# Kernel tuning notes

Measured on AMD Instinct MI355X. Metric: run time of the kernel, lower is better.

Reference implementation:

```python
import jax, jax.numpy as jnp
from jax import lax


D_MODEL = 1024
BATCH = 8
SEQ = 4096
DEPTH = 2

CTX_LEN = 256
GRID_W = 64
N_BRANCH = 4
BR_W = D_MODEL // N_BRANCH
HEAD_DIM = 64
HEADS = BR_W // HEAD_DIM
N_PARTS = 12
P_IN = N_PARTS * BR_W
CHUNK = 64
GLA_LR = 16
GLA_NORMALIZER = 16.0
RWKV_DECAY_LR = 64
RWKV_A_LR = 64
RWKV_G_LR = 160
D_FF = 2816
ROPE_BASE = 10000.0
EPS = 1e-6


def _rmsnorm(x, g):
    xf = x.astype(jnp.float32)
    y = xf * lax.rsqrt(jnp.mean(xf * xf, axis=-1, keepdims=True) + EPS)
    return y.astype(x.dtype) * g


def _head_norm(o, g, center):
    of = o.astype(jnp.float32)
    if center:
        of = of - jnp.mean(of, axis=-1, keepdims=True)
    of = of * lax.rsqrt(jnp.mean(of * of, axis=-1, keepdims=True) + EPS)
    B, T, H, d = o.shape
    return of.reshape(B, T, H * d) * g


def _heads(x):
    B, T, _ = x.shape
    return x.reshape(B, T, HEADS, HEAD_DIM).transpose(0, 2, 1, 3)


def _unheads(x):
    return x.transpose(0, 2, 1, 3)


def _to_chunks(x):
    B, H, T, d = x.shape
    return x.reshape(B, H, T // CHUNK, CHUNK, d).transpose(2, 0, 1, 3, 4)


def _from_chunks(x):
    N, B, H, C, d = x.shape
    return x.transpose(1, 2, 0, 3, 4).reshape(B, H, N * C, d)


def _neighbours(x):
    xp = jnp.pad(x, ((0, 0), (1, 1), (0, 0)))
    return xp[:, :-2], xp[:, 2:]


def _dwconv3(x, w):
    prev, nxt = _neighbours(x)
    return prev * w[0] + x * w[1] + nxt * w[2]


def _axial_rope(T):
    rows = T // GRID_W
    row = jnp.repeat(jnp.arange(rows, dtype=jnp.float32), GRID_W)
    col = jnp.tile(jnp.arange(GRID_W, dtype=jnp.float32), rows)
    n_freq = HEAD_DIM // 4
    inv = ROPE_BASE ** (-jnp.arange(n_freq, dtype=jnp.float32) / n_freq)
    ang = jnp.concatenate([row[:, None] * inv, col[:, None] * inv], axis=-1)
    return jnp.cos(ang), jnp.sin(ang)


def _rope(x, cos, sin):
    half = x.shape[-1] // 2
    x1, x2 = x[..., :half], x[..., half:]
    return jnp.concatenate([x1 * cos - x2 * sin, x1 * sin + x2 * cos], axis=-1)


def _gla_scan(q, k, v, log_a, s0, reverse):
    if s0 is None:
        s0 = jnp.zeros(q.shape[:2] + (q.shape[-1], v.shape[-1]), jnp.float32)
    if reverse:
        q, k, v, log_a = (jnp.flip(t, axis=2) for t in (q, k, v, log_a))
    tri = jnp.tril(jnp.ones((CHUNK, CHUNK), dtype=bool))[:, :, None]

    def step(s, inp):
        qc, kc, vc, ac = inp
        b = jnp.cumsum(ac, axis=2)
        diff = b[:, :, :, None, :] - b[:, :, None, :, :]
        decay = jnp.where(tri, jnp.exp(jnp.where(tri, diff, 0.0)), 0.0)
        scores = jnp.einsum('bhid,bhjd,bhijd->bhij', qc, kc, decay)
        o = (jnp.einsum('bhij,bhje->bhie', scores, vc)
             + jnp.einsum('bhid,bhde->bhie', qc * jnp.exp(b), s))
        b_end = b[:, :, -1:, :]
        s = (jnp.swapaxes(jnp.exp(b_end), 2, 3) * s
             + jnp.einsum('bhjd,bhje->bhde', kc * jnp.exp(b_end - b), vc))
        return s, o

    s, o = lax.scan(step, s0, tuple(_to_chunks(t) for t in (q, k, v, log_a)))
    o = _from_chunks(o)
    if reverse:
        o = jnp.flip(o, axis=2)
    return o, s


def _ret_log_decay(direction):
    expo = -5.0 - jnp.arange(HEADS, dtype=jnp.float32)
    if direction == 1:
        expo = expo[::-1]
    return jnp.log1p(-jnp.exp2(expo))


def _ret_scan(q, k, v, log_g, s0, reverse):
    if s0 is None:
        s0 = jnp.zeros(q.shape[:2] + (q.shape[-1], v.shape[-1]), jnp.float32)
    if reverse:
        q, k, v = (jnp.flip(t, axis=2) for t in (q, k, v))
    pos = jnp.arange(CHUNK, dtype=jnp.float32)
    rel = pos[:, None] - pos[None, :]
    tri = rel >= 0
    dmat = jnp.where(tri, jnp.exp(jnp.where(tri, rel, 0.0) * log_g[:, None, None]), 0.0)
    q_dec = jnp.exp((pos + 1.0) * log_g[:, None])[:, :, None]
    k_dec = jnp.exp((CHUNK - 1.0 - pos) * log_g[:, None])[:, :, None]
    c_dec = jnp.exp(CHUNK * log_g)[:, None, None]

    def step(s, inp):
        qc, kc, vc = inp
        scores = jnp.einsum('bhid,bhjd->bhij', qc, kc) * dmat
        o = (jnp.einsum('bhij,bhje->bhie', scores, vc)
             + jnp.einsum('bhid,bhde->bhie', qc * q_dec, s))
        s = c_dec * s + jnp.einsum('bhjd,bhje->bhde', kc * k_dec, vc)
        return s, o

    s, o = lax.scan(step, s0, tuple(_to_chunks(t) for t in (q, k, v)))
    o = _from_chunks(o)
    if reverse:
        o = jnp.flip(o, axis=2)
    return o, s


def _rwkv_scan(r, w, k, v, a, b, s0, reverse):
    if s0 is None:
        B, T, H, d = r.shape
        s0 = jnp.zeros((B, H, d, d), jnp.float32)
    xs = tuple(jnp.moveaxis(t, 1, 0) for t in (r, w, k, v, a, b))
    if reverse:
        xs = tuple(jnp.flip(t, axis=0) for t in xs)

    def step(s, inp):
        rt, wt, kt, vt, at, bt = inp
        sa = jnp.einsum('bhvk,bhk->bhv', s, at)
        s = (s * wt[:, :, None, :] + sa[..., None] * bt[:, :, None, :]
             + vt[..., None] * kt[:, :, None, :])
        return s, jnp.einsum('bhvk,bhk->bhv', s, rt)

    s, ys = lax.scan(step, s0, xs)
    if reverse:
        ys = jnp.flip(ys, axis=0)
    return jnp.moveaxis(ys, 0, 1), s


def _bidir(scan_fn, lat_dirs, ctx_dirs):
    out_l = 0.0
    out_c = 0.0
    for dr in range(2):
        oc, sc = scan_fn(*ctx_dirs[dr], None, dr == 1)
        ol, _ = scan_fn(*lat_dirs[dr], sc, dr == 1)
        out_l = out_l + ol
        out_c = out_c + oc
    return out_l, out_c


def _gla_feats(h, q, k, v, lp):
    f32 = jnp.float32
    q = _heads(q).astype(f32) * HEAD_DIM ** -0.5
    k = _heads(k).astype(f32)
    v = _heads(v).astype(f32)
    dirs = []
    for dr in range(2):
        z = (h @ lp['gla_wa1'][dr]) @ lp['gla_wa2'][dr] + lp['gla_ba'][dr]
        log_a = _heads(jax.nn.log_sigmoid(z.astype(f32)) / GLA_NORMALIZER)
        dirs.append((q, k, v, log_a))
    return dirs


def _ret_feats(q, k, v, rope):
    f32 = jnp.float32
    q = _heads(q).astype(f32)
    k = _heads(k).astype(f32) * HEAD_DIM ** -0.5
    v = _heads(v).astype(f32)
    if rope is not None:
        q = _rope(q, *rope)
        k = _rope(k, *rope)
    return [(q, k, v, _ret_log_decay(dr)) for dr in range(2)]


def _rwkv_feats(h, r, k, v, lp):
    f32 = jnp.float32
    B, T, _ = h.shape
    shp = (B, T, HEADS, HEAD_DIM)
    r, k, v = jnp.split(_dwconv3(jnp.concatenate([r, k, v], axis=-1), lp['rwkv_conv']), 3, axis=-1)
    prev, nxt = _neighbours(h)
    xx = 0.5 * (prev + nxt) - h
    xw = h + xx * lp['rwkv_mu'][0]
    xa = h + xx * lp['rwkv_mu'][1]
    xg = h + xx * lp['rwkv_mu'][2]
    g = jax.nn.sigmoid(xg @ lp['rwkv_g1']) @ lp['rwkv_g2']
    kk = (k * lp['rwkv_kk']).astype(f32).reshape(shp)
    kk = kk * lax.rsqrt(jnp.sum(kk * kk, axis=-1, keepdims=True) + EPS)
    r4 = r.astype(f32).reshape(shp)
    v4 = v.astype(f32).reshape(shp)
    rk = lp['rwkv_rk'].reshape(HEADS, HEAD_DIM)
    dirs = []
    bonus = 0.0
    for dr in range(2):
        w_raw = -jax.nn.softplus(-(lp['rwkv_w0'][dr] + jnp.tanh(xw @ lp['rwkv_w1'][dr]) @ lp['rwkv_w2'][dr])) - 0.5
        decay = jnp.exp(-jnp.exp(w_raw.astype(f32))).reshape(shp)
        a = jax.nn.sigmoid(lp['rwkv_a0'][dr] + (xa @ lp['rwkv_a1'][dr]) @ lp['rwkv_a2'][dr]).astype(f32)
        kd = (k.astype(f32) * (1.0 + (a - 1.0) * lp['rwkv_ka'])).reshape(shp)
        a4 = a.reshape(shp)
        dirs.append((r4, decay, kd, v4, -kk, kk * a4))
        bonus = bonus + jnp.sum(r4 * kd * rk, axis=-1, keepdims=True) * v4
    return dirs, bonus, g


def _fourier(f):
    B, T, _ = f.shape
    fg = f.astype(jnp.float32).reshape(B, T, HEADS, HEAD_DIM)
    return jnp.real(jnp.fft.fft2(fg, axes=(1, 3), norm='ortho')).reshape(B, T, BR_W)


def _branch_outputs(parts, o_gla, o_ret, y_rwkv, bonus, g_rwkv, lp):
    f32 = jnp.float32
    dt = parts[0].dtype
    B, T, _ = parts[0].shape
    gla = _head_norm(_unheads(o_gla), lp['gla_gn'], False) * jax.nn.silu(parts[3].astype(f32))
    ret = _head_norm(_unheads(o_ret), lp['ret_gn'], True) * jax.nn.silu(parts[7].astype(f32))
    rwkv = (_head_norm(y_rwkv, lp['rwkv_gn'], True) + bonus.reshape(B, T, BR_W)) * g_rwkv.astype(f32)
    fnet = _fourier(parts[11])
    return [t.astype(dt) for t in (gla, ret, rwkv, fnet)]


def _merge(h, outs, lp):
    z = 0.0
    for i in range(N_BRANCH):
        gate = jax.nn.sigmoid(h @ lp['w_gate'][i] + lp['b_gate'][i])
        z = z + gate * (outs[i] @ lp['w_br'][i])
    return z @ lp['w_out']


def _hybrid_mixer(h, hc, lp, rope, need_ctx):
    pl = jnp.split(h @ lp['w_in'], N_PARTS, axis=-1)
    pc = jnp.split(hc @ lp['w_in'], N_PARTS, axis=-1)
    o_gla, o_gla_c = _bidir(_gla_scan, _gla_feats(h, pl[0], pl[1], pl[2], lp),
                            _gla_feats(hc, pc[0], pc[1], pc[2], lp))
    o_ret, o_ret_c = _bidir(_ret_scan, _ret_feats(pl[4], pl[5], pl[6], rope),
                            _ret_feats(pc[4], pc[5], pc[6], None))
    rl_dirs, rl_bonus, rl_g = _rwkv_feats(h, pl[8], pl[9], pl[10], lp)
    rc_dirs, rc_bonus, rc_g = _rwkv_feats(hc, pc[8], pc[9], pc[10], lp)
    y_rwkv, y_rwkv_c = _bidir(_rwkv_scan, rl_dirs, rc_dirs)
    y = _merge(h, _branch_outputs(pl, o_gla, o_ret, y_rwkv, rl_bonus, rl_g, lp), lp)
    if not need_ctx:
        return y, None
    yc = _merge(hc, _branch_outputs(pc, o_gla_c, o_ret_c, y_rwkv_c, rc_bonus, rc_g, lp), lp)
    return y, yc


def _conv_ffn(h, lp):
    a, u = jnp.split(h @ lp['ffn_up'], 2, axis=-1)
    a = _dwconv3(a, lp['ffn_conv']) + lp['ffn_conv_b']
    return (jax.nn.silu(a) * u) @ lp['ffn_down']


def _modulation(cvec, w, b):
    return jnp.split(jax.nn.silu(cvec) @ w + b, 6, axis=-1)


def setup_inputs(seed: int = 0) -> dict:
    key = jax.random.key(seed)
    keys = jax.random.split(key, 40)
    L, D, F = DEPTH, D_MODEL, D_FF
# ... rest of the reference not shown
```

## Files before the change

kernel.hip:

```cpp
#include <hip/hip_runtime.h>
#include <hip/hip_cooperative_groups.h>
#include <cstdio>
namespace cg = cooperative_groups;

#ifndef USE_COOP
#define USE_COOP 1
#endif

#define LAS __attribute__((address_space(3)))
typedef unsigned short bf16_t;
typedef short bf16x8 __attribute__((ext_vector_type(8)));
typedef float f32x4 __attribute__((ext_vector_type(4)));
typedef unsigned u32x4 __attribute__((ext_vector_type(4)));
typedef unsigned u32x2 __attribute__((ext_vector_type(2)));

constexpr int DM = 1024, NBATCH = 8, TL = 4096, TC = 256, NLAYER = 2;
constexpr int NHB = 4;
constexpr int RLH = NHB * TL;
constexpr int RCH = NHB * TC;
constexpr int RH = RLH + RCH;
constexpr int N1 = 4352, NMAIN = 2816, NAUX = 1536, K2 = 512, N2 = 1792, DFF = 2816;
constexpr float EPSF = 1e-6f;
constexpr int NWG_SCAN = 192;

constexpr size_t al256(size_t x) { return (x + 255) & ~(size_t)255; }
constexpr size_t WS_W1T = 0;
constexpr size_t WS_WGT = WS_W1T + (size_t)N1 * 1024 * 2;
constexpr size_t WS_W2T = WS_WGT + (size_t)4096 * 1024 * 2;
constexpr size_t WS_WBRT = WS_W2T + (size_t)N2 * K2 * 2;
constexpr size_t WS_WOUTT = WS_WBRT + (size_t)4 * 1024 * 256 * 2;
constexpr size_t WS_WUPT = WS_WOUTT + (size_t)1024 * 1024 * 2;
constexpr size_t WS_WDNT = WS_WUPT + (size_t)5632 * 1024 * 2;
constexpr size_t WS_CMAT = WS_WDNT + (size_t)1024 * 2816 * 2;
constexpr size_t WS_SMAT = WS_CMAT + (size_t)2048 * 2048 * 2;
constexpr size_t WS_MODP = WS_SMAT + (size_t)2048 * 2048 * 2;
constexpr size_t WS_MOD = WS_MODP + (size_t)16 * 2 * 9 * 6144 * 4;
constexpr size_t WS_ROPE = WS_MOD + (size_t)2 * 9 * 6144 * 4;
constexpr size_t WS_XCTX = WS_ROPE + (size_t)4096 * 32 * 2 * 4;
constexpr size_t WS_GR2048 = WS_XCTX + (size_t)2048 * 1024 * 4;
constexpr size_t WS_GC = WS_GR2048 + (size_t)4 * 256 * 4;
constexpr size_t WS_NYQP = WS_GC + (size_t)4 * 256 * 512 * 2;
constexpr size_t WS_ERT = WS_NYQP + (size_t)4 * 32 * 256 * 4;
constexpr size_t WS_OIT = WS_ERT + (size_t)1024 * 2048 * 2;
constexpr size_t WS_FC = WS_OIT + (size_t)1024 * 2048 * 2;
constexpr size_t WS_FS = WS_FC + (size_t)2048 * 1024 * 4;
constexpr size_t WS_HB = WS_FS + (size_t)2048 * 1024 * 4;
constexpr size_t WS_BIG = WS_HB + (size_t)RH * 1024 * 2;
constexpr size_t ARR2 = (size_t)RH * 256 * 2, ARR4 = (size_t)RH * 256 * 4;
constexpr size_t WS_PMAIN = WS_BIG;
constexpr size_t WS_PRE2 = WS_PMAIN + (size_t)RH * NMAIN * 2;
constexpr size_t WS_SCIN = WS_PRE2 + (size_t)RH * N2 * 2;
constexpr size_t WS_PAUX = WS_SCIN;
constexpr size_t WS_A2 = WS_PAUX + (size_t)RH * NAUX * 2;
constexpr size_t WS_RW_R = WS_SCIN, WS_RW_V = WS_RW_R + ARR2, WS_RW_NKK = WS_RW_V + ARR2, WS_RW_B = WS_RW_NKK + ARR2  ,
                 WS_RW_KD = WS_RW_B + 2 * ARR2  , WS_RW_W = WS_RW_KD + 2 * ARR2  , WS_GA = WS_RW_W + 2 * ARR4  ,
                 WS_GRW = WS_GA + 2 * ARR4, WS_BONUS = WS_GRW + ARR2, WS_SCIN_END = WS_BONUS + ARR4;
constexpr size_t WS_SO = WS_PRE2;
constexpr size_t WS_OUTS = WS_SCIN;
constexpr size_t WS_Z = WS_OUTS + (size_t)RH * 1024 * 2;
constexpr size_t WS_GBUF = WS_PMAIN;
constexpr size_t WS_U = WS_PMAIN;
constexpr size_t WS_ACT = WS_U + (size_t)RH * 5632 * 2;
constexpr size_t WS_END = (WS_SCIN_END > WS_ACT + (size_t)RH * 2816 * 2) ? WS_SCIN_END : WS_ACT + (size_t)RH * 2816 * 2;
static_assert(6 * ARR2 <= (size_t)RH * N2 * 2, "scan outs fit PRE2");
static_assert(WS_Z + (size_t)RH * 1024 * 2 <= WS_GRW, "outs+z inside dead scan inputs");
static_assert(WS_GBUF + (size_t)RH * 4096 * 2 <= WS_SCIN, "gbuf fits");
static_assert(WS_A2 + (size_t)RH * K2 * 2 <= WS_SCIN_END, "a2 fits");

constexpr int LDS_BYTES = 131072 + 8192;

struct KArgs {
    const float* in[37];
    float* out;
    unsigned char* ws;
    int step_lo, step_hi;
};
struct Params { float* out; unsigned char* ws; };

extern __shared__ __attribute__((aligned(16))) unsigned char g_shm[];
#define IN(k) (((const float* const*)(g_shm + 131072))[k])

__device__ __forceinline__ int get_tid() { int t = threadIdx.x; asm volatile("" : "+v"(t)); return t; }
__device__ __forceinline__ float bf2f(bf16_t b) { return __uint_as_float(((unsigned)b) << 16); }
__device__ __forceinline__ bf16_t f2bf(float f) { unsigned u = __float_as_uint(f); u += 0x7FFFu + ((u >> 16) & 1u); return (bf16_t)(u >> 16); }
__device__ __forceinline__ unsigned cvt_pk_bf16(float lo, float hi) { unsigned r; asm volatile("v_cvt_pk_bf16_f32 %0, %1, %2" : "=v"(r) : "v"(lo), "v"(hi)); return r; }
__device__ __forceinline__ float sigmoidf_(float x) { return __builtin_amdgcn_rcpf(1.0f + __expf(-x)); }
__device__ __forceinline__ float siluf_(float x) { return x * sigmoidf_(x); }
__device__ __forceinline__ float softplusf_(float x) { return fmaxf(x, 0.f) + log1pf(__expf(-fabsf(x))); }
__device__ __forceinline__ float wave_sum(float v) {
#pragma unroll
    for (int o = 32; o > 0; o >>= 1) v += __shfl_xor(v, o, 64);
    return v;
}
template <int CTRL> __device__ __forceinline__ float dpp_f(float x) { return __int_as_float(__builtin_amdgcn_update_dpp(0, __float_as_int(x), CTRL, 0xF, 0xF, false)); }
__device__ __forceinline__ float row16_allsum(float x) {
    x += dpp_f<0x128>(x); x += dpp_f<0x124>(x); x += dpp_f<0x122>(x); x += dpp_f<0x121>(x); return x;
}
__device__ __forceinline__ void rowinfo(int r, int& isctx, int& bl, int& t) {
    if (r < RLH) { isctx = 0; bl = r >> 12; t = r & 4095; } else { const int rc = r - RLH; isctx = 1; bl = rc >> 8; t = rc & 255; }
}
__device__ __forceinline__ float* xrow_ptr(const Params& p, int half, int r) {
    int isctx, bl, t; rowinfo(r, isctx, bl, t); const int b = half * NHB + bl;
    return isctx ? ((float*)(p.ws + WS_XCTX) + ((size_t)b * TC + t) * DM) : (p.out + ((size_t)b * TL + t) * DM);
}

constexpr int BM = 256, BN = 128, BK = 64, HTB = 128 * BK * 2, STG = 3 * HTB, NXCD = 8, WGM = 8;
__device__ __forceinline__ int lds_byte(int r, int c) { const int st = (r >> 4) * 2 + (c >> 5), rr = r & 15, cc = c & 31, ob = rr * 64 + cc * 2; return st * 1024 + (ob ^ (((ob >> 9) & 1) << 5)); }
__device__ __forceinline__ void stage_rc(int b, int& R, int& C) { const int st = b / 1024, sb = b % 1024, swz = sb ^ (((sb >> 9) & 1) << 5); R = (st >> 1) * 16 + swz / 64; C = (st & 1) * 32 + (swz % 64) / 2; }
__device__ __forceinline__ int perm32(int rho) { const int n = rho >> 4, i = rho & 15; return 8 * (i >> 2) + 4 * n + (i & 3); }

struct Unit { int pm, pn, seg; };
struct Sched {
    int nM, nN, nseg, ntiles, G, c;
    __device__ void init(int M, int N, int nseg_, int G_, int c_) { nM = M / BM; nN = N / BN; nseg = nseg_; ntiles = nM * nN; G = G_; c = c_; }
    __device__ bool next(int i, Unit& u) const {
        const int ti = i / nseg; const long L = (long)ti * G + c; if (L >= ntiles) return false;
        u.seg = i - ti * nseg;
        int wgid = (int)L; { const int q = ntiles / NXCD, r = ntiles % NXCD, xcd = wgid % NXCD, off = wgid / NXCD; wgid = (xcd < r ? xcd * (q + 1) : r * (q + 1) + (xcd - r) * q) + off; }
        const int nig = WGM * nN, gid = wgid / nig, fm = gid * WGM, gsz = (nM - fm) < WGM ? (nM - fm) : WGM;
        u.pm = fm + ((wgid % nig) % gsz); u.pn = (wgid % nig) / gsz; return true;
    }
};
struct Prob {
    const bf16_t* A; const bf16_t* Bt; int lda, ldb, nt; size_t a_seg, b_seg;
    __device__ __forceinline__ void ptrs(const Unit& u, const char*& a, const char*& b) const {
        a = (const char*)(A + (size_t)u.pm * BM * lda + (size_t)u.seg * a_seg);
        b = (const char*)(Bt + (size_t)u.pn * BN * ldb + (size_t)u.seg * b_seg);
    }
};

typedef f32x4 Acc[4][4];
__device__ __forceinline__ void acc_zero(Acc& acc) {
#pragma unroll
    for (int m = 0; m < 4; ++m)
#pragma unroll
        for (int n = 0; n < 4; ++n) acc[m][n] = (f32x4){0.f, 0.f, 0.f, 0.f};
}
struct EpiU;
__device__ __forceinline__ void epi_apply(const EpiU& E, int mode, const Acc& acc, const Unit& u, int wr, int wc, int fr, int fq);
__device__ __forceinline__ void epi_rescale(const EpiU& E, Acc& acc, const Unit& u, int wr, int wc, int fr, int fq);
__device__ __forceinline__ int epi_mode(const EpiU& E);

__device__ __forceinline__ void gemm_phase(LAS unsigned char* lds, const Prob P, const Sched& S, const EpiU& E) {
    const int tid = get_tid(), wid = __builtin_amdgcn_readfirstlane(tid >> 6), lane = tid & 63, wr = wid >> 1, wc = wid & 1, fr = lane & 15, fq = lane >> 4;
    const int nt = P.nt; const int mode = epi_mode(E); const bool perm = mode < 4;
    unsigned voffA[2], voffB[2];
#pragma unroll
    for (int i = 0; i < 2; ++i) { int R, C; stage_rc(tid * 16 + i * 8192, R, C); const int Rb = perm ? ((R & ~31) + perm32(R & 31)) : R;
        voffA[i] = (unsigned)(R * P.lda + C) * 2u; voffB[i] = (unsigned)(Rb * P.ldb + C) * 2u; }
    const size_t kstep = (size_t)(BK * 2), hstepA = (size_t)128 * P.lda * 2;
    const unsigned ldsw = (unsigned)wid * 1024u;
    const int aoff = (wr >> 1) * HTB + lds_byte((wr & 1) * 64 + fr, fq * 8), boff = 2 * HTB + lds_byte(wc * 64 + fr, fq * 8);
#define G_STAGE1(bufoff, gbase, voff) do { _Pragma("unroll") for (int _i = 0; _i < 2; ++_i) \
        __builtin_amdgcn_global_load_lds((const unsigned*)((const char*)(gbase) + (voff)[_i]), (LAS unsigned*)(lds + (bufoff) + ldsw + _i * 8192), 16, 0, 0); } while (0)
#define G_STAGE(s, ga, gb) do { G_STAGE1((s) * STG, ga, voffA); G_STAGE1((s) * STG + HTB, (ga) + hstepA, voffA); G_STAGE1((s) * STG + 2 * HTB, gb, voffB); } while (0)
#define G_WAIT_V(n) asm volatile("s_waitcnt vmcnt(" #n ")" ::: "memory")
#define G_BAR do { asm volatile("" ::: "memory"); __builtin_amdgcn_s_barrier(); asm volatile("" ::: "memory"); } while (0)
    Unit cur, nxt; int ui = 0;
    if (!S.next(0, cur)) return;
    Acc acc; acc_zero(acc);
    const char* cA; const char* cB; P.ptrs(cur, cA, cB);
    G_STAGE(0, cA, cB);
    for (;;) {
        const bool has_next = S.next(ui + 1, nxt);
        const char* nA = cA; const char* nB = cB; if (has_next) P.ptrs(nxt, nA, nB);
        for (int t = 0; t < nt; ++t) {
            const int s = t & 1;
            if (t + 1 < nt) { G_STAGE(s ^ 1, cA + (size_t)(t + 1) * kstep, cB + (size_t)(t + 1) * kstep); G_WAIT_V(6); }
            else if (has_next) { G_STAGE(s ^ 1, nA, nB); G_WAIT_V(6); }
            else { G_WAIT_V(0); }
            G_BAR;
            bf16x8 Af[4][2], Bf[4][2];
#pragma unroll
            for (int m = 0; m < 4; ++m)
#pragma unroll
                for (int k = 0; k < 2; ++k) Af[m][k] = *(const LAS bf16x8*)(lds + s * STG + aoff + m * 2048 + k * 1024);
#pragma unroll
            for (int n = 0; n < 4; ++n)
#pragma unroll
                for (int k = 0; k < 2; ++k) Bf[n][k] = *(const LAS bf16x8*)(lds + s * STG + boff + n * 2048 + k * 1024);
#pragma unroll
            for (int k = 0; k < 2; ++k)
#pragma unroll
                for (int m = 0; m < 4; ++m)
#pragma unroll
                    for (int n = 0; n < 4; ++n) acc[m][n] = __builtin_amdgcn_mfma_f32_16x16x32_bf16(Bf[n][k], Af[m][k], acc[m][n], 0, 0, 0);
            asm volatile("s_waitcnt lgkmcnt(0)" ::: "memory");
            G_BAR;
        }
        epi_apply(E, mode, acc, cur, wr, wc, fr, fq);
        if (mode == 3 && cur.seg < 3) epi_rescale(E, acc, cur, wr, wc, fr, fq); else acc_zero(acc);
        if (!has_next) break;
        cur = nxt; cA = nA; cB = nB; ++ui;
    }
    G_BAR;
#undef G_STAGE1
#undef G_STAGE
#undef G_WAIT_V
#undef G_BAR
// ... 251 lines not shown
    const int bl = seq >> 3, h = (seq >> 1) & 3, dr = seq & 1;
    const int rowl = wv * 4 + rrow;
    const int row = rhalf * 32 + rowl;
    const size_t AE = (size_t)RH * 256;
    float* buf = (float*)shm;
    float* ybuf = (float*)(shm + 98304);
    const int sst = tid >> 4, sc4 = (tid & 15) * 4;
    const bf16_t* pm = (const bf16_t*)(p.ws + WS_PMAIN);
    float gam = 1.0f; if (MIX == 2) { const int hh = dr ? (3 - h) : h; gam = 1.0f - exp2f(-5.0f - (float)hh); }
    f32x4 st = (f32x4){0.f, 0.f, 0.f, 0.f};
    f32x4 rg[6];
    constexpr int NCH = (TC + TL) / 32;
    auto tokrow = [&](int pidx) -> int { if (pidx < TC) { const int tt = dr ? (TC - 1 - pidx) : pidx; return RLH + bl * TC + tt; } const int q = pidx - TC; const int tt = dr ? (TL - 1 - q) : q; return bl * TL + tt; };
    auto ld_bf4 = [&](const bf16_t* base, size_t off) -> f32x4 { const u32x2 w = *(const u32x2*)(base + off); f32x4 v; v[0] = __uint_as_float(w.x << 16); v[1] = __uint_as_float(w.x & 0xFFFF0000u); v[2] = __uint_as_float(w.y << 16); v[3] = __uint_as_float(w.y & 0xFFFF0000u); return v; };
    auto load_regs = [&](int ch) {
        const int r = tokrow(ch * 32 + sst); const int c = h * 64 + sc4;
        if (MIX == 0) { const size_t o = (size_t)r * 256 + c;
            rg[0] = ld_bf4((const bf16_t*)(p.ws + WS_RW_NKK), o); rg[1] = *(const f32x4*)((const float*)(p.ws + WS_RW_W) + dr * AE + o);
            rg[2] = ld_bf4((const bf16_t*)(p.ws + WS_RW_B), dr * AE + o); rg[3] = ld_bf4((const bf16_t*)(p.ws + WS_RW_KD), dr * AE + o);
            rg[4] = ld_bf4((const bf16_t*)(p.ws + WS_RW_R), o); rg[5] = ld_bf4((const bf16_t*)(p.ws + WS_RW_V), o);
        } else if (MIX == 1) { const size_t o = (size_t)r * NMAIN + c;
            rg[1] = *(const f32x4*)((const float*)(p.ws + WS_GA) + dr * AE + (size_t)r * 256 + c);
            rg[3] = ld_bf4(pm, o + 256); rg[4] = ld_bf4(pm, o); rg[5] = ld_bf4(pm, o + 512);
        } else { const size_t o = (size_t)r * NMAIN + 1024 + c;
            rg[3] = ld_bf4(pm, o + 256); rg[4] = ld_bf4(pm, o); rg[5] = ld_bf4(pm, o + 512); }
    };
    auto store_lds = [&](int b) {
        float* bb = buf + (size_t)b * 6 * 2048 + sst * 64 + sc4;
        if (MIX == 0) { *(f32x4*)(bb) = rg[0]; *(f32x4*)(bb + 2 * 2048) = rg[2]; }
        if (MIX != 2) *(f32x4*)(bb + 1 * 2048) = rg[1];
        *(f32x4*)(bb + 3 * 2048) = rg[3]; *(f32x4*)(bb + 4 * 2048) = rg[4]; *(f32x4*)(bb + 5 * 2048) = rg[5];
    };
    bf16_t* outb = (bf16_t*)(p.ws + WS_SO) + (size_t)((MIX == 0 ? 4 : (MIX == 1 ? 0 : 2)) + dr) * AE;
    load_regs(0); store_lds(0); __syncthreads();
    for (int ch = 0; ch < NCH; ++ch) {
        if (ch + 1 < NCH) load_regs(ch + 1);
        const float* bb = buf + (size_t)(ch & 1) * 6 * 2048; float* yb = ybuf + (ch & 1) * 1024;
#pragma unroll 2
        for (int s = 0; s < 32; ++s) {
            const float* bs = bb + s * 64 + ks * 4;
            const f32x4 kd = *(const f32x4*)(bs + 3 * 2048), rv = *(const f32x4*)(bs + 4 * 2048); const float vv = bb[5 * 2048 + s * 64 + row];
            if (MIX == 0) {
                const f32x4 a = *(const f32x4*)(bs), w = *(const f32x4*)(bs + 1 * 2048), b = *(const f32x4*)(bs + 2 * 2048);
                float sa = st[0] * a[0] + st[1] * a[1] + st[2] * a[2] + st[3] * a[3]; sa = row16_allsum(sa);
#pragma unroll
                for (int j = 0; j < 4; ++j) st[j] = st[j] * w[j] + (sa * b[j] + vv * kd[j]);
            } else if (MIX == 1) {
                const f32x4 w = *(const f32x4*)(bs + 1 * 2048);
#pragma unroll
                for (int j = 0; j < 4; ++j) st[j] = st[j] * w[j] + vv * kd[j];
            } else {
#pragma unroll
                for (int j = 0; j < 4; ++j) st[j] = st[j] * gam + vv * kd[j];
            }
            float y = st[0] * rv[0] + st[1] * rv[1] + st[2] * rv[2] + st[3] * rv[3]; y = row16_allsum(y);
            if (ks == 0) yb[s * 32 + rowl] = y;
        }
        if (ch + 1 < NCH) store_lds((ch + 1) & 1);
        __syncthreads();
        { const int s = tid >> 4, r2 = (tid & 15) * 2; const int r = tokrow(ch * 32 + s);
          const unsigned w = cvt_pk_bf16(yb[s * 32 + r2], yb[s * 32 + r2 + 1]);
          *(unsigned*)(outb + (size_t)r * 256 + h * 64 + rhalf * 32 + r2) = w; }
    }
}

__device__ void ph_branch(const Params& p, int l, int nrows, float* shf) {
    const int tid = get_tid(), wv = tid >> 6, d = tid & 63;
    if (tid < 256) { float s, c2; sincospif((float)tid * (1.0f / 128.0f), &s, &c2); shf[tid] = c2; shf[256 + tid] = s; }
    __syncthreads();
    const bf16_t* pm = (const bf16_t*)(p.ws + WS_PMAIN); const bf16_t* so = (const bf16_t*)(p.ws + WS_SO); const size_t AE = (size_t)RH * 256;
    const bf16_t* grw = (const bf16_t*)(p.ws + WS_GRW); const float* bon = (const float*)(p.ws + WS_BONUS);
    const float* fc = (const float*)(p.ws + WS_FC); const float* fs = (const float*)(p.ws + WS_FS); const float* g2048 = (const float*)(p.ws + WS_GR2048);
    const float* nyq = (const float*)(p.ws + WS_NYQP); const bf16_t* gc = (const bf16_t*)(p.ws + WS_GC);
    bf16_t* outs = (bf16_t*)(p.ws + WS_OUTS);
    for (int it = blockIdx.x * 8 + wv; it < nrows * 4; it += gridDim.x * 8) {
        const int r = it >> 2, h = it & 3, c = h * 64 + d; const size_t o = (size_t)r * 256 + c;
        int isctx, bl, t; rowinfo(r, isctx, bl, t);
        const bf16_t* pc = pm + (size_t)r * NMAIN;
        float og = bf2f(so[0 * AE + o]) + bf2f(so[1 * AE + o]);
        { const float ms = wave_sum(og * og) * (1.0f / 64.0f); og = og * rsqrtf(ms + EPSF) * IN(12)[l * 256 + c] * siluf_(bf2f(pc[768 + c])); }
        float orr = bf2f(so[2 * AE + o]) + bf2f(so[3 * AE + o]);
        { const float mean = wave_sum(orr) * (1.0f / 64.0f); orr -= mean; const float var = wave_sum(orr * orr) * (1.0f / 64.0f); orr = orr * rsqrtf(var + EPSF) * IN(13)[l * 256 + c] * siluf_(bf2f(pc[1792 + c])); }
        float ow = bf2f(so[4 * AE + o]) + bf2f(so[5 * AE + o]);
        { const float mean = wave_sum(ow) * (1.0f / 64.0f); ow -= mean; const float var = wave_sum(ow * ow) * (1.0f / 64.0f); ow = (ow * rsqrtf(var + EPSF) * IN(27)[l * 256 + c] + bon[o]) * bf2f(grw[o]); }
        float of;
        if (!isctx) {
            const float sg = (t & 1) ? -1.0f : 1.0f; const int col = bl * 256 + c;
            if (t < 2048) of = fc[(size_t)t * 1024 + col] + fs[(size_t)t * 1024 + col] + sg * g2048[col];
            else if (t == 2048) { float a = 0.f; for (int s = 0; s < 32; ++s) a += nyq[((size_t)bl * 32 + s) * 256 + c]; of = a; }
            else { const int t2 = 4096 - t; of = fc[(size_t)t2 * 1024 + col] - fs[(size_t)t2 * 1024 + col] + sg * g2048[col]; }
            of *= (1.0f / 512.0f);
        } else {
            float a = 0.f; const bf16_t* gb = gc + (size_t)bl * 256 * 512 + c;
            for (int tt = 0; tt < 256; ++tt) { const int m = (tt * t) & 255; a += shf[m] * bf2f(gb[(size_t)tt * 512]) + shf[256 + m] * bf2f(gb[(size_t)tt * 512 + 256]); }
            of = a * (1.0f / 128.0f);
        }
        bf16_t* orow = outs + (size_t)r * 1024 + c;
        orow[0] = f2bf(og); orow[256] = f2bf(orr); orow[512] = f2bf(ow); orow[768] = f2bf(of);
    }
}

__device__ void ph_act(const Params& p, int l, int nrows) {
    const size_t gt = (size_t)blockIdx.x * 512 + get_tid(), gn = (size_t)gridDim.x * 512;
    const bf16_t* U = (const bf16_t*)(p.ws + WS_U); bf16_t* A = (bf16_t*)(p.ws + WS_ACT);
    const float* cw = IN(33) + (size_t)l * 3 * DFF; const float* cb = IN(34) + (size_t)l * DFF;
    const size_t items = (size_t)nrows * 352;
    for (size_t it = gt; it < items; it += gn) {
        const int r = (int)(it / 352), j0 = (int)(it % 352) * 8;
        int isctx, bl, t; rowinfo(r, isctx, bl, t); const int slen = isctx ? TC : TL; const bool hp = t > 0, hn = t < slen - 1;
        const bf16_t* uc = U + (size_t)r * 5632 + j0;
        const u32x4 z4 = (u32x4){0u, 0u, 0u, 0u};
        const u32x4 ac = *(const u32x4*)uc, ap = hp ? *(const u32x4*)(uc - 5632) : z4, an = hn ? *(const u32x4*)(uc + 5632) : z4, uu = *(const u32x4*)(uc + 2816);
        float o[8];
#pragma unroll
        for (int j = 0; j < 8; ++j) { const unsigned wcur = ac[j >> 1], wp = ap[j >> 1], wn = an[j >> 1], wu = uu[j >> 1];
            const float xc = (j & 1) ? __uint_as_float(wcur & 0xFFFF0000u) : __uint_as_float(wcur << 16), xp = (j & 1) ? __uint_as_float(wp & 0xFFFF0000u) : __uint_as_float(wp << 16),
                        xn = (j & 1) ? __uint_as_float(wn & 0xFFFF0000u) : __uint_as_float(wn << 16), xu = (j & 1) ? __uint_as_float(wu & 0xFFFF0000u) : __uint_as_float(wu << 16);
            const float a = xp * cw[j0 + j] + xc * cw[DFF + j0 + j] + xn * cw[2 * DFF + j0 + j] + cb[j0 + j];
            o[j] = siluf_(a) * xu; }
        u32x4 w; w.x = cvt_pk_bf16(o[0], o[1]); w.y = cvt_pk_bf16(o[2], o[3]); w.z = cvt_pk_bf16(o[4], o[5]); w.w = cvt_pk_bf16(o[6], o[7]);
        *(u32x4*)(A + (size_t)r * DFF + j0) = w;
    }
}

#ifndef SUBMASK
#define SUBMASK 0x3FFF
#define ALLSTEPS 1
#endif
#define ON(s) (((SUBMASK) >> (s)) & 1)
constexpr int STEPS_PER_PASS = 14, NSTEPS = 2 + 4 * STEPS_PER_PASS + 1;

__device__ __forceinline__ void run_step(const Params& p, int step, unsigned char* shm) {
    float* shf = (float*)shm; LAS unsigned char* lds = (LAS unsigned char*)shm;
    const int G = gridDim.x, c = blockIdx.x;
#ifdef ALLSTEPS
    if (step == 0) { ph_setup(p, shf); return; }
    if (step == 1) { ph_modreduce(p); ph_wconv(p, 0, shf); return; }
    if (step == NSTEPS - 1) { ph_final(p); return; }
#endif
    const int ps = step - 2, pass = ps / STEPS_PER_PASS, sub = ps % STEPS_PER_PASS, l = pass >> 1, half = pass & 1;
    const bool need_ctx = (l == 0); const int Mpost = need_ctx ? RH : RLH;
    const float* modl = (const float*)(p.ws + WS_MOD) + (size_t)l * 9 * 6144;
    Sched S; Prob P; EpiU E{}; bool do_gemm = false;
    E.xlat = p.out; E.xctx = (float*)(p.ws + WS_XCTX); E.half = half; E.modl = modl;
    switch (sub) {
    case 0: if (ON(0)) { if (l == 1 && half == 0) ph_wconv(p, 1, shf); ph_norm(p, l, half, 0, RH); } break;
    case 1: if (ON(1)) { S.init(RH, N1, 1, G, c); P = Prob{(const bf16_t*)(p.ws + WS_HB), (const bf16_t*)(p.ws + WS_W1T), 1024, 1024, 16, 0, 0};
        E.mode = 0; E.O = p.ws + WS_PMAIN; E.O2 = p.ws + WS_PAUX; do_gemm = true; } break;
    case 2: if (ON(2)) ph_prepA(p, shf); break;
    case 3: if (ON(3)) { S.init(RH, N2, 1, G, c); P = Prob{(const bf16_t*)(p.ws + WS_A2), (const bf16_t*)(p.ws + WS_W2T), K2, K2, K2 / 64, 0, 0};
        E.mode = 1; E.O = p.ws + WS_PRE2; E.ldc = N2; do_gemm = true; } break;
    case 4: if (ON(4)) ph_prepB(p, l); break;
    case 5: if (ON(5)) { if (c < NWG_SCAN) { const int seq = c / 6, rem = c % 6, mix = rem >> 1, rhalf = rem & 1;
            if (mix == 0) scan_body<0>(p, seq, rhalf, shm); else if (mix == 1) scan_body<1>(p, seq, rhalf, shm); else scan_body<2>(p, seq, rhalf, shm);
        } else {
            S.init(2048, 1024, 2, G - NWG_SCAN, c - NWG_SCAN);
            P = Prob{(const bf16_t*)(p.ws + WS_CMAT), (const bf16_t*)(p.ws + WS_ERT), 2048, 2048, 32, (size_t)2048 * 2048, (size_t)1024 * 2048};
            E.mode = 5; E.O = p.ws + WS_FC; E.ldc = 1024; E.seg_stride = (size_t)2048 * 1024; do_gemm = true; } }
        break;
    case 6: if (ON(6)) ph_branch(p, l, Mpost, shf); break;
    case 7: if (ON(7)) { S.init(Mpost, 4096, 1, G, c); P = Prob{(const bf16_t*)(p.ws + WS_HB), (const bf16_t*)(p.ws + WS_WGT), 1024, 1024, 16, 0, 0};
        E.mode = 2; E.O = p.ws + WS_GBUF; E.ldc = 4096; E.bias = IN(29) + (size_t)l * 4096; do_gemm = true; } break;
    case 8: if (ON(8)) { S.init(Mpost, 1024, 4, G, c); P = Prob{(const bf16_t*)(p.ws + WS_OUTS), (const bf16_t*)(p.ws + WS_WBRT), 1024, 256, 4, 256, (size_t)1024 * 256};
        E.mode = 3; E.O = p.ws + WS_Z; E.O2 = p.ws + WS_GBUF; do_gemm = true; } break;
    case 9: if (ON(9)) { S.init(Mpost, 1024, 1, G, c); P = Prob{(const bf16_t*)(p.ws + WS_Z), (const bf16_t*)(p.ws + WS_WOUTT), 1024, 1024, 16, 0, 0};
        E.mode = 4; E.gidx = 2; do_gemm = true; } break;
    case 10: if (ON(10)) ph_norm(p, l, half, 1, Mpost); break;
    case 11: if (ON(11)) { S.init(Mpost, 5632, 1, G, c); P = Prob{(const bf16_t*)(p.ws + WS_HB), (const bf16_t*)(p.ws + WS_WUPT), 1024, 1024, 16, 0, 0};
        E.mode = 1; E.O = p.ws + WS_U; E.ldc = 5632; do_gemm = true; } break;
    case 12: if (ON(12)) ph_act(p, l, Mpost); break;
    case 13: if (ON(13)) { S.init(Mpost, 1024, 1, G, c); P = Prob{(const bf16_t*)(p.ws + WS_ACT), (const bf16_t*)(p.ws + WS_WDNT), DFF, DFF, DFF / 64, 0, 0};
        E.mode = 4; E.gidx = 5; do_gemm = true; } break;
    }
    if (do_gemm) gemm_phase(lds, P, S, E);
}

__global__ void __launch_bounds__(512, 2) fwd_megakernel(KArgs ka) {
    unsigned char* shm = g_shm;
    cg::grid_group grid = cg::this_grid();
    if (threadIdx.x == 0) {
#pragma unroll
        for (int i = 0; i < 37; ++i) ((const float**)(g_shm + 131072))[i] = ka.in[i];
    }
    __syncthreads();
    for (int step = ka.step_lo; step < ka.step_hi; ++step) {
        Params p; p.out = ka.out; p.ws = ka.ws;
        asm volatile("" : "+s"(p.out), "+s"(p.ws));
        run_step(p, step, shm);
        if (step + 1 < ka.step_hi) { __syncthreads(); grid.sync(); }
    }
}

extern "C" void kernel_launch(void* const* d_in, const int* in_sizes, int n_in, void* d_out, int out_size, void* d_ws, size_t ws_size, hipStream_t stream) {
    static int grid = 0;
    if (grid == 0) {
        if (n_in != 37 || ws_size < WS_END) { fprintf(stderr, "kernel_launch: need 37 inputs and >= %zu bytes of workspace; got n_in %d, ws %zu\n", (size_t)WS_END, n_in, ws_size); grid = -1; return; }
        if (hipFuncSetAttribute((const void*)fwd_megakernel, hipFuncAttributeMaxDynamicSharedMemorySize, LDS_BYTES) != hipSuccess) { fprintf(stderr, "kernel_launch: hipFuncSetAttribute failed\n"); grid = -1; return; }
        int dev = 0, cus = 0, per_cu = 0; (void)hipGetDevice(&dev); (void)hipDeviceGetAttribute(&cus, hipDeviceAttributeMultiprocessorCount, dev);
        (void)hipOccupancyMaxActiveBlocksPerMultiprocessor(&per_cu, (const void*)fwd_megakernel, 512, LDS_BYTES);
        if (per_cu < 1 || cus != 256) fprintf(stderr, "kernel_launch: note: cus %d per_cu %d\n", cus, per_cu);
        (void)hipGetLastError();
        grid = 256;
    }
    if (grid < 0) return;
    KArgs p{};
    for (int i = 0; i < 37; ++i) p.in[i] = (const float*)d_in[i];
    p.out = (float*)d_out; p.ws = (unsigned char*)d_ws;
#if USE_COOP
    p.step_lo = 0; p.step_hi = NSTEPS;
    void* args[] = {&p};
    hipError_t e = hipLaunchCooperativeKernel((const void*)fwd_megakernel, dim3(grid), dim3(512), args, LDS_BYTES, stream);
    if (e != hipSuccess) fprintf(stderr, "cooperative launch failed: %s\n", hipGetErrorString(e));
#else
    for (int s = 0; s < NSTEPS; ++s) { p.step_lo = s; p.step_hi = s + 1; hipLaunchKernelGGL(fwd_megakernel, dim3(grid), dim3(512), LDS_BYTES, stream, p); }
#endif
}
```

Before: 11.88 ms.

## Replace cooperative grid.sync with hierarchical per-XCD atomic barrier

```diff
diff --git a/kernel.hip b/kernel.hip
--- a/kernel.hip
+++ b/kernel.hip
@@ -44,7 +44,8 @@
 constexpr size_t WS_OIT = WS_ERT + (size_t)1024 * 2048 * 2;
 constexpr size_t WS_FC = WS_OIT + (size_t)1024 * 2048 * 2;
 constexpr size_t WS_FS = WS_FC + (size_t)2048 * 1024 * 4;
-constexpr size_t WS_HB = WS_FS + (size_t)2048 * 1024 * 4;
+constexpr size_t WS_BAR = WS_FS + (size_t)2048 * 1024 * 4;
+constexpr size_t WS_HB = WS_BAR + 16384;
 constexpr size_t WS_BIG = WS_HB + (size_t)RH * 1024 * 2;
 constexpr size_t ARR2 = (size_t)RH * 256 * 2, ARR4 = (size_t)RH * 256 * 4;
 constexpr size_t WS_PMAIN = WS_BIG;
@@ -602,7 +603,11 @@
         E.mode = 1; E.O = p.ws + WS_PRE2; E.ldc = N2; do_gemm = true; } break;
     case 4: if (ON(4)) ph_prepB(p, l); break;
     case 5: if (ON(5)) { if (c < NWG_SCAN) { const int seq = c / 6, rem = c % 6, mix = rem >> 1, rhalf = rem & 1;
-            if (mix == 0) scan_body<0>(p, seq, rhalf, shm); else if (mix == 1) scan_body<1>(p, seq, rhalf, shm); else scan_body<2>(p, seq, rhalf, shm);
+#ifndef REP_SCAN
+#define REP_SCAN 1
+#endif
+            for (int rep = 0; rep < REP_SCAN; ++rep) { __syncthreads();
+            if (mix == 0) scan_body<0>(p, seq, rhalf, shm); else if (mix == 1) scan_body<1>(p, seq, rhalf, shm); else scan_body<2>(p, seq, rhalf, shm); }
         } else {
             S.init(2048, 1024, 2, G - NWG_SCAN, c - NWG_SCAN);
             P = Prob{(const bf16_t*)(p.ws + WS_CMAT), (const bf16_t*)(p.ws + WS_ERT), 2048, 2048, 32, (size_t)2048 * 2048, (size_t)1024 * 2048};
@@ -622,7 +627,73 @@
     case 13: if (ON(13)) { S.init(Mpost, 1024, 1, G, c); P = Prob{(const bf16_t*)(p.ws + WS_ACT), (const bf16_t*)(p.ws + WS_WDNT), DFF, DFF, DFF / 64, 0, 0};
         E.mode = 4; E.gidx = 5; do_gemm = true; } break;
     }
-    if (do_gemm) gemm_phase(lds, P, S, E);
+#ifndef REP_GEMM
+#define REP_GEMM 1
+#endif
+    if (do_gemm) { gemm_phase(lds, P, S, E);
+        if (REP_GEMM > 1 && E.mode != 4 && sub != 5) for (int rep = 1; rep < REP_GEMM; ++rep) gemm_phase(lds, P, S, E); }
+}
+
+
+#define XB_TMO      128
+#define XB_XCNT(j)  (256  + 64 * (j))
+#define XB_XSUB(j)  (1280 + 64 * (j))
+#define XB_XGEN(j)  (2304 + 64 * (j))
+#define XB_TOP      3328
+#define XB_TOPGEN   3392
+#define XCD_BAR_WORDS 3456
+#define XB_SPIN_CAP (1u << 22)
+__device__ __forceinline__ unsigned xb_ld(unsigned* p)              { return __hip_atomic_load(p, __ATOMIC_RELAXED, __HIP_MEMORY_SCOPE_AGENT); }
+__device__ __forceinline__ unsigned xb_add(unsigned* p, unsigned v) { return __hip_atomic_fetch_add(p, v, __ATOMIC_RELAXED, __HIP_MEMORY_SCOPE_AGENT); }
+__device__ __forceinline__ unsigned xb_xcc_id() { return (unsigned)__builtin_amdgcn_s_getreg((3 << 11) | 20) & 0xFu; }
+#define XB_SPIN(cond, bar) do { unsigned _sp = 0; while (cond) { __builtin_amdgcn_s_sleep(1); \
+    if ((++_sp & 255u) == 0u) { if (xb_ld(&(bar)[XB_TMO])) break; if (_sp > XB_SPIN_CAP) { atomicAdd(&(bar)[XB_TMO], 1u); break; } } } } while (0)
+struct XcdBarrier { unsigned* bar; unsigned x; volatile LAS unsigned* st; };
+__device__ __forceinline__ XcdBarrier xcd_barrier_post(unsigned* bar, volatile LAS unsigned* st) {
+    XcdBarrier b; b.bar = bar; b.x = xb_xcc_id(); b.st = st;
+    if (threadIdx.x == 0) (void)xb_add(&bar[XB_XCNT(b.x)], 1u);
+    return b;
+}
+__device__ __forceinline__ void xcd_barrier_complete(unsigned* bar, unsigned x, unsigned& nloc, unsigned& nx) {
+    const unsigned G = gridDim.x * gridDim.y * gridDim.z;
+    unsigned sum, cnt, mine, sp = 0u;
+    for (;;) {
+        sum = 0u; cnt = 0u; mine = 0u;
+#pragma unroll
+        for (unsigned j = 0; j < 16; ++j) { const unsigned c = xb_ld(&bar[XB_XCNT(j)]); sum += c; cnt += (c > 0u) ? 1u : 0u; mine = (j == x) ? c : mine; }
+        if (sum == G) break;
+        __builtin_amdgcn_s_sleep(1);
+        if ((++sp & 255u) == 0u) { if (xb_ld(&bar[XB_TMO])) break; if (sp > XB_SPIN_CAP) { atomicAdd(&bar[XB_TMO], 1u); break; } }
+    }
+    nloc = mine > 0u ? mine : 1u; nx = cnt > 0u ? cnt : 1u;
+}
+__device__ __forceinline__ void xcd_barrier(const XcdBarrier& b) {
+    asm volatile("s_waitcnt vmcnt(0)" ::: "memory");
+    __syncthreads();
+    if (threadIdx.x == 0) {
+        unsigned* bar = b.bar;
+        __builtin_amdgcn_s_waitcnt(0);
+        unsigned nloc = b.st[0], nx = b.st[1];
+        if (nloc == 0u) { xcd_barrier_complete(bar, b.x, nloc, nx); b.st[0] = nloc; b.st[1] = nx; }
+        const unsigned old = xb_add(&bar[XB_XSUB(b.x)], 1u);
+        const unsigned gen = old / nloc;
+        if (old + 1u == (gen + 1u) * nloc) {
+            __builtin_amdgcn_fence(__ATOMIC_RELEASE, "agent");
+            asm volatile("s_waitcnt vmcnt(0)" ::: "memory");
+            const unsigned og = xb_add(&bar[XB_TOP], 1u);
+            const unsigned tg = og / nx;
+            if (og + 1u == (tg + 1u) * nx) xb_add(&bar[XB_TOPGEN], 1u);
+            else XB_SPIN(xb_ld(&bar[XB_TOPGEN]) == tg, bar);
+            __builtin_amdgcn_fence(__ATOMIC_ACQUIRE, "agent");
+            xb_add(&bar[XB_XGEN(b.x)], 1u);
+            asm volatile("s_waitcnt vmcnt(0)" ::: "memory");
+        } else {
+            XB_SPIN(xb_ld(&bar[XB_XGEN(b.x)]) == gen, bar);
+            __builtin_amdgcn_fence(__ATOMIC_ACQUIRE, "agent");
+            asm volatile("s_waitcnt vmcnt(0)" ::: "memory");
+        }
+    }
+    __syncthreads();
 }
 
 __global__ void __launch_bounds__(512, 2) fwd_megakernel(KArgs ka) {
@@ -631,13 +702,15 @@
     if (threadIdx.x == 0) {
 #pragma unroll
         for (int i = 0; i < 37; ++i) ((const float**)(g_shm + 131072))[i] = ka.in[i];
+        ((unsigned*)(g_shm + 131072 + 512))[0] = 0u; ((unsigned*)(g_shm + 131072 + 512))[1] = 0u;
     }
     __syncthreads();
+    XcdBarrier xb = xcd_barrier_post((unsigned*)(ka.ws + WS_BAR), (volatile LAS unsigned*)((LAS unsigned char*)g_shm + 131072 + 512));
     for (int step = ka.step_lo; step < ka.step_hi; ++step) {
         Params p; p.out = ka.out; p.ws = ka.ws;
         asm volatile("" : "+s"(p.out), "+s"(p.ws));
         run_step(p, step, shm);
-        if (step + 1 < ka.step_hi) { __syncthreads(); grid.sync(); }
+        if (step + 1 < ka.step_hi) { if (step == ka.step_lo) { __syncthreads(); grid.sync(); } else xcd_barrier(xb); }
     }
 }
 
@@ -653,6 +726,7 @@
         grid = 256;
     }
     if (grid < 0) return;
+    if (hipMemsetAsync((char*)d_ws + WS_BAR, 0, 16384, stream) != hipSuccess) { fprintf(stderr, "kernel_launch: memset of barrier words failed\n"); return; }
     KArgs p{};
     for (int i = 0; i < 37; ++i) p.in[i] = (const float*)d_in[i];
     p.out = (float*)d_out; p.ws = (unsigned char*)d_ws;
```

Measured after the change: 10.77 ms. 1.1x faster.
